# Optimization experiments

Hardware: AMD Instinct MI355X
Metric: run time of the kernel (lower is better)

The kernel has to match this reference:

```python
import math
import jax, jax.numpy as jnp
from jax import lax

D_MODEL = 1024
BATCH = 16
SEQ = 4096
DEPTH = 1
DEC_BATCH = 8
DEC_SEQ = 16

CHUNK = 64
EPS = 1e-6
N_MOD = 6
HG_HEADS = 8
HG_DK = 128
HG_DV = D_MODEL // HG_HEADS
HG_WIDTH = HG_HEADS * HG_DV
HG_KW = HG_HEADS * HG_DK
SSM_EXPAND = 2
SSM_D_INNER = SSM_EXPAND * D_MODEL
SSM_HEADDIM = 64
SSM_HEADS = SSM_D_INNER // SSM_HEADDIM
SSM_GROUPS = 4
SSM_HPG = SSM_HEADS // SSM_GROUPS
SSM_STATE = 128
SSM_CONV = 4
SSM_XBC = SSM_D_INNER + 2 * SSM_GROUPS * SSM_STATE
IN_SIZES = (HG_KW, HG_KW, HG_WIDTH, HG_WIDTH, SSM_D_INNER, SSM_XBC, SSM_HEADS, D_MODEL, D_MODEL)
IN_COLS = sum(IN_SIZES)
PEER_HEADS = 8
PEER_NKEYS = 128
PEER_EXPERTS = PEER_NKEYS * PEER_NKEYS
PEER_TOPK = 16
PEER_DK = 256
PEER_DK_HALF = PEER_DK // 2
PEER_BLOCK = 256


def _rms(x):
    xf = x.astype(jnp.float32)
    return xf * lax.rsqrt(jnp.mean(xf * xf, axis=-1, keepdims=True) + EPS)


def _to_blocks(a, blk):
    b, t = a.shape[0], a.shape[1]
    return jnp.moveaxis(a.reshape((b, t // blk, blk) + a.shape[2:]), 1, 0)


def _from_blocks(a):
    n, b, l = a.shape[0], a.shape[1], a.shape[2]
    return jnp.moveaxis(a, 0, 1).reshape((b, n * l) + a.shape[3:])


def _gla_chunked(q, k, v, logf, s0, blk):
    causal = jnp.tril(jnp.ones((blk, blk), dtype=bool))[None, :, :, None, None]

    def step(s, inp):
        qb, kb, vb, gb = inp
        g = jnp.cumsum(gb, axis=1)
        decay = jnp.exp(jnp.where(causal, g[:, :, None] - g[:, None, :], -jnp.inf))
        att = jnp.einsum('bihk,bjhk,bijhk->bhij', qb, kb, decay)
        o = (jnp.einsum('bhij,bjhv->bihv', att, vb)
             + jnp.einsum('bihk,bhkv->bihv', qb * jnp.exp(g), s))
        g_last = g[:, -1]
        s = (jnp.exp(g_last)[..., None] * s
             + jnp.einsum('bjhk,bjhv->bhkv', kb * jnp.exp(g_last[:, None] - g), vb))
        return s, o

    s_fin, o = lax.scan(step, s0, (_to_blocks(q, blk), _to_blocks(k, blk),
                                   _to_blocks(v, blk), _to_blocks(logf, blk)))
    return _from_blocks(o), s_fin


def _ssd_chunked(x, dt, a_neg, bm, cm, s0, blk):
    bn, t = x.shape[0], x.shape[1]
    xg = x.reshape(bn, t, SSM_GROUPS, SSM_HPG, SSM_HEADDIM)
    dtg = dt.reshape(bn, t, SSM_GROUPS, SSM_HPG)
    ag = (dt * a_neg).reshape(bn, t, SSM_GROUPS, SSM_HPG)
    h0 = s0.reshape(bn, SSM_GROUPS, SSM_HPG, SSM_HEADDIM, SSM_STATE)
    causal = jnp.tril(jnp.ones((blk, blk), dtype=bool))

    def step(h, inp):
        xb, dtb, ab, bb, cb = inp
        acum = jnp.cumsum(ab, axis=1)
        ac = jnp.transpose(acum, (0, 2, 3, 1))
        dtt = jnp.transpose(dtb, (0, 2, 3, 1))
        seg = jnp.exp(jnp.where(causal, ac[..., :, None] - ac[..., None, :], -jnp.inf))
        cbm = jnp.einsum('bign,bjgn->bgij', cb, bb)
        w = cbm[:, :, None] * seg * dtt[..., None, :]
        y = (jnp.einsum('bgrij,bjgrp->bigrp', w, xb)
             + jnp.einsum('bign,bgrpn->bigrp', cb, h) * jnp.exp(acum)[..., None])
        a_last = ac[..., -1]
        wd = jnp.exp(a_last[..., None] - ac) * dtt
        h = (jnp.exp(a_last)[..., None, None] * h
             + jnp.einsum('bjgn,bgrj,bjgrp->bgrpn', bb, wd, xb))
        return h, y

    h_fin, y = lax.scan(step, h0, (_to_blocks(xg, blk), _to_blocks(dtg, blk), _to_blocks(ag, blk),
                                   _to_blocks(bm, blk), _to_blocks(cm, blk)))
    y = _from_blocks(y).reshape(bn, t, SSM_HEADS, SSM_HEADDIM)
    return y, h_fin.reshape(bn, SSM_HEADS, SSM_HEADDIM, SSM_STATE)


def _token_mixer(h, s_hg, s_ssm, conv_buf, lb, w_in, hg_norm_w, conv_w, conv_b, dt_bias, a_log,
                 ssm_d, ssm_norm_w, w_branch_a, w_branch_b, w_out):
    f32 = jnp.float32
    bn, t = h.shape[0], h.shape[1]
    blk = min(CHUNK, t)
    proj = h @ w_in
    cuts = []
    acc = 0
    for s in IN_SIZES[:-1]:
        acc += s
        cuts.append(acc)
    q_r, f_r, i_r, g_r, z, xbc, dt_r, ga_r, gb_r = jnp.split(proj, cuts, axis=-1)

    q = jax.nn.silu(q_r.astype(f32)).reshape(bn, t, HG_HEADS, HG_DK)
    ff = f_r.astype(f32)
    logf = jnp.log(lb + (1.0 - lb) * jax.nn.sigmoid(ff)).reshape(bn, t, HG_HEADS, HG_DK)
    k = ((1.0 - lb) * jax.nn.sigmoid(-ff)).reshape(bn, t, HG_HEADS, HG_DK)
    v = i_r.astype(f32).reshape(bn, t, HG_HEADS, HG_DV)
    o, s_hg_new = _gla_chunked(q, k, v, logf, s_hg.astype(f32), blk)
    o = (_rms(o) * hg_norm_w.astype(f32).reshape(HG_HEADS, HG_DV)).reshape(bn, t, HG_WIDTH)
    o = (o * jax.nn.silu(g_r.astype(f32))).astype(h.dtype)
    pa = o @ w_branch_a

    xp = jnp.concatenate([conv_buf.astype(xbc.dtype), xbc], axis=1)
    conv_new = xp[:, xp.shape[1] - (SSM_CONV - 1):]
    xc = conv_b + xp[:, 0:t] * conv_w[0]
    for j in range(1, SSM_CONV):
        xc = xc + xp[:, j:j + t] * conv_w[j]
    xc = jax.nn.silu(xc.astype(f32))
    xs, bm, cm = jnp.split(xc, [SSM_D_INNER, SSM_D_INNER + SSM_GROUPS * SSM_STATE], axis=-1)
    xs = xs.reshape(bn, t, SSM_HEADS, SSM_HEADDIM)
    bm = bm.reshape(bn, t, SSM_GROUPS, SSM_STATE)
    cm = cm.reshape(bn, t, SSM_GROUPS, SSM_STATE)
    dt = jax.nn.softplus(dt_r.astype(f32) + dt_bias.astype(f32))
    a_neg = -jnp.exp(a_log.astype(f32))
    y, s_ssm_new = _ssd_chunked(xs, dt, a_neg, bm, cm, s_ssm.astype(f32), blk)
    y = y + ssm_d.astype(f32)[:, None] * xs
    y = y.reshape(bn, t, SSM_D_INNER) * jax.nn.silu(z.astype(f32))
    y = _rms(y.reshape(bn, t, SSM_GROUPS, SSM_D_INNER // SSM_GROUPS)).reshape(bn, t, SSM_D_INNER)
    y = (y * ssm_norm_w.astype(f32)).astype(h.dtype)
    pb = y @ w_branch_b

    merged = jax.nn.sigmoid(ga_r) * pa + jax.nn.sigmoid(gb_r) * pb
    return (merged @ w_out, s_hg_new.astype(s_hg.dtype), s_ssm_new.astype(s_ssm.dtype),
            conv_new.astype(conv_buf.dtype))


def _peer(h, wq, keys1, keys2, u, v):
    f32 = jnp.float32
    bn, t, d = h.shape
    n = bn * t
    blk = min(PEER_BLOCK, n)
    pad = (-n) % blk
    tok = jnp.pad(h.reshape(n, d), ((0, pad), (0, 0))).reshape(-1, blk, d)
    k1 = keys1.astype(f32)
    k2 = keys2.astype(f32)

    def one(tb):
        q = (tb @ wq).astype(f32).reshape(blk, PEER_HEADS, 2, PEER_DK_HALF)
        s1 = jnp.einsum('thd,hkd->thk', q[:, :, 0], k1)
        s2 = jnp.einsum('thd,hkd->thk', q[:, :, 1], k2)
        v1, i1 = lax.top_k(s1, PEER_TOPK)
        v2, i2 = lax.top_k(s2, PEER_TOPK)
        cand = (v1[..., :, None] + v2[..., None, :]).reshape(blk, PEER_HEADS, PEER_TOPK * PEER_TOPK)
        cidx = (i1[..., :, None] * PEER_NKEYS + i2[..., None, :]).reshape(blk, PEER_HEADS, PEER_TOPK * PEER_TOPK)
        sv, si = lax.top_k(cand, PEER_TOPK)
        eidx = jnp.take_along_axis(cidx, si, axis=-1)
        gw = jax.nn.softmax(sv, axis=-1)
        ue = jnp.take(u, eidx, axis=0)
        act = jax.nn.gelu(jnp.einsum('td,thed->the', tb, ue).astype(f32), approximate=False)
        ve = jnp.take(v, eidx, axis=0)
        return jnp.einsum('the,thed->td', (gw * act).astype(tb.dtype), ve)

    out = lax.map(one, tok).reshape(-1, d)[:n]
    return out.reshape(bn, t, d)


def _layer(x, c, s_hg, s_ssm, conv_buf, lb, w_ada, b_ada, norm1_w, w_in, hg_norm_w, conv_w, conv_b,
           dt_bias, a_log, ssm_d, ssm_norm_w, w_branch_a, w_branch_b, w_out, norm2_w,
           peer_wq, peer_keys1, peer_keys2, peer_u, peer_v):
    mod = (jax.nn.silu(c) @ w_ada + b_ada)[:, None, :]
    sh1, sc1, g1, sh2, sc2, g2 = jnp.split(mod, N_MOD, axis=-1)
    h = (_rms(x) * norm1_w * (1.0 + sc1) + sh1).astype(x.dtype)
    mix, s_hg_new, s_ssm_new, conv_new = _token_mixer(
        h, s_hg, s_ssm, conv_buf, lb, w_in, hg_norm_w, conv_w, conv_b, dt_bias, a_log,
        ssm_d, ssm_norm_w, w_branch_a, w_branch_b, w_out)
    x = x + g1 * mix
    h2 = (_rms(x) * norm2_w * (1.0 + sc2) + sh2).astype(x.dtype)
    x = x + g2 * _peer(h2, peer_wq, peer_keys1, peer_keys2, peer_u, peer_v)
    return x, s_hg_new, s_ssm_new, conv_new


def setup_inputs(seed: int = 0) -> dict:
    key = jax.random.key(seed)
    ks = jax.random.split(key, 32)
    nrm = jax.random.normal
    f32 = jnp.float32
    dt0 = jnp.exp(jax.random.uniform(ks[14], (DEPTH, SSM_HEADS), minval=math.log(1e-3), maxval=math.log(1e-1)))
    return {
        'x_prompt': nrm(ks[0], (BATCH, SEQ, D_MODEL), f32),
        'x_sample': nrm(ks[1], (DEC_BATCH, DEC_SEQ, D_MODEL), f32),
        'c_prompt': nrm(ks[2], (BATCH, D_MODEL), f32),
        'c_sample': nrm(ks[3], (DEC_BATCH, D_MODEL), f32),
        'state_hgrn': 0.5 * nrm(ks[4], (DEPTH, DEC_BATCH, HG_HEADS, HG_DK, HG_DV), f32),
        'state_ssm': 0.1 * nrm(ks[5], (DEPTH, DEC_BATCH, SSM_HEADS, SSM_HEADDIM, SSM_STATE), f32),
        'state_conv': nrm(ks[6], (DEPTH, DEC_BATCH, SSM_CONV - 1, SSM_XBC), f32),
        'w_ada': 0.3 * D_MODEL ** -0.5 * nrm(ks[7], (DEPTH, D_MODEL, N_MOD * D_MODEL), f32),
        'b_ada': 0.02 * nrm(ks[8], (DEPTH, N_MOD * D_MODEL), f32),
        'norm1_w': 1.0 + 0.02 * nrm(ks[9], (DEPTH, D_MODEL), f32),
        'w_in': D_MODEL ** -0.5 * nrm(ks[10], (DEPTH, D_MODEL, IN_COLS), f32),
        'hgrn_lower_bounds': 0.1 * nrm(ks[11], (DEPTH + 1, HG_KW), f32),
        'hgrn_norm_w': 1.0 + 0.02 * nrm(ks[12], (DEPTH, HG_WIDTH), f32),
        'conv_w': SSM_CONV ** -0.5 * nrm(ks[13], (DEPTH, SSM_CONV, SSM_XBC), f32),
        'conv_b': 0.02 * nrm(ks[15], (DEPTH, SSM_XBC), f32),
        'dt_bias': dt0 + jnp.log(-jnp.expm1(-dt0)),
        'a_log': jnp.log(jax.random.uniform(ks[16], (DEPTH, SSM_HEADS), minval=1.0, maxval=16.0)),
        'ssm_d': 1.0 + 0.02 * nrm(ks[17], (DEPTH, SSM_HEADS), f32),
        'ssm_norm_w': 1.0 + 0.02 * nrm(ks[18], (DEPTH, SSM_D_INNER), f32),
# ... rest of the reference not shown
```

## Files before the change

### kernel.hip

```cpp
#include <hip/hip_runtime.h>
#include <hip/hip_cooperative_groups.h>
#include <hip/hip_fp16.h>
#include <cstdio>
namespace cg = cooperative_groups;

#define LAS __attribute__((address_space(3)))
typedef unsigned short bf16_t;
typedef short bf16x8 __attribute__((ext_vector_type(8)));
typedef float f32x4 __attribute__((ext_vector_type(4)));
typedef unsigned u32x4 __attribute__((ext_vector_type(4)));
typedef unsigned u32x2 __attribute__((ext_vector_type(2)));
typedef __bf16 bf2_t __attribute__((ext_vector_type(2)));

constexpr int NP = 65536, NS = 128, NR = NP + NS, MP = 65792;
constexpr int LDS_BYTES = 163840;

constexpr size_t WS_WHG = 0;
constexpr size_t WS_WSS = WS_WHG + (size_t)4096 * 1024 * 2;
constexpr size_t WS_WG  = WS_WSS + (size_t)5376 * 1024 * 2;
constexpr size_t WS_WA  = WS_WG + (size_t)2048 * 1024 * 2;
constexpr size_t WS_WB  = WS_WA + (size_t)1024 * 1024 * 2;
constexpr size_t WS_WO  = WS_WB + (size_t)1024 * 2048 * 2;
constexpr size_t WS_WQ  = WS_WO + (size_t)1024 * 1024 * 2;
constexpr size_t WS_K1  = WS_WQ + (size_t)2048 * 1024 * 2;
// ... 878 lines not shown
            const int hh_ = h0 + mhh;
            float* sout = s < 16 ? p.out + OFF_SSMP + (size_t)(s * 32 + hh_) * 8192 : p.out + OFF_SSMS + (size_t)((s - 16) * 32 + hh_) * 8192;
            (void)sout;
#pragma unroll
            for (int nn = 0; nn < 2; ++nn)
#pragma unroll
                for (int pt = 0; pt < 4; ++pt) {
                    const int nt = 2 * mw + nn;
                    if (s >= 16) Hs[nn][pt] = *(const f32x4*)(p.in[I_SSSM] + (size_t)((s - 16) * 32 + hh_) * 8192 + (16 * pt + c) * 128 + 16 * nt + 4 * q);
                    else Hs[nn][pt] = (f32x4){0.f, 0.f, 0.f, 0.f};
                    u32x2 o; o.x = pk2(Hs[nn][pt][0], Hs[nn][pt][1]); o.y = pk2(Hs[nn][pt][2], Hs[nn][pt][3]);
                    *(LAS u32x2*)(SSD_HT(mhh) + (16 * pt + c) * SN + 16 * nt + 4 * q) = o;
                }
        }
        u32x4 nx0, nx1, nz0, nz1, nb0, nb1, nc0, nc1; float ndt;
#define SSD_LOAD(CHK) do { const int _rb = row0 + (CHK) * 64; const int _l0 = (CHK) * 64; \
            const bf16_t* _r0 = P + (size_t)(_rb + lrow) * 5120; const bf16_t* _r1 = _r0 + (size_t)32 * 5120; \
            const bool _ok0 = _l0 + lrow < T, _ok1 = _l0 + lrow + 32 < T; \
            const int _xo = h0 * 64 + 8 * lcg, _bo = 4096 + grp * 128 + 8 * lcg; \
            nz0 = _ok0 ? *(const u32x4*)(_r0 + _xo) : zero4; nx0 = _ok0 ? *(const u32x4*)(_r0 + 2048 + _xo) : zero4; \
            nb0 = _ok0 ? *(const u32x4*)(_r0 + _bo) : zero4; nc0 = _ok0 ? *(const u32x4*)(_r0 + _bo + 512) : zero4; \
            nz1 = _ok1 ? *(const u32x4*)(_r1 + _xo) : zero4; nx1 = _ok1 ? *(const u32x4*)(_r1 + 2048 + _xo) : zero4; \
            nb1 = _ok1 ? *(const u32x4*)(_r1 + _bo) : zero4; nc1 = _ok1 ? *(const u32x4*)(_r1 + _bo + 512) : zero4; \
            ndt = (w < 2 && _l0 + lane < T) ? DT[(size_t)(_rb + lane) * 32 + h0 + w] : 0.f; } while (0)
        SSD_LOAD(0);
        for (int chk = 0; chk < nch; ++chk) {
            const int rbase = row0 + chk * 64;
            const u32x4 cx0 = nx0, cx1 = nx1, cz0 = nz0, cz1 = nz1, cb0 = nb0, cb1 = nb1, cc0 = nc0, cc1 = nc1; const float cdt = ndt;
            if (w < 2) {
                float ar = cdt * a_neg;
#pragma unroll
                for (int d = 1; d < 64; d <<= 1) { const float v = __shfl_up(ar, d); if (lane >= d) ar += v; }
                const float al = __shfl(ar, 63);
                SSD_DTV(w)[lane] = cdt; SSD_ACU(w)[lane] = ar; SSD_WDV(w)[lane] = __expf(al - ar) * cdt; SSD_EAV(w)[lane] = __expf(ar);
            }
            __syncthreads();
            {
                const float wd0 = SSD_WDV(lhh)[lrow], wd1 = SSD_WDV(lhh)[lrow + 32];
                u32x4 xh0, xh1;
#pragma unroll
                for (int j = 0; j < 4; ++j) { xh0[j] = pk2(bflo(cx0[j]) * wd0, bfhi(cx0[j]) * wd0); xh1[j] = pk2(bflo(cx1[j]) * wd1, bfhi(cx1[j]) * wd1); }
                *(LAS u32x4*)(SSD_XS(lhh) + lrow * SJ + 8 * lcl) = cx0; *(LAS u32x4*)(SSD_XS(lhh) + (lrow + 32) * SJ + 8 * lcl) = cx1;
                *(LAS u32x4*)(SSD_XH(lhh) + lrow * SJ + 8 * lcl) = xh0; *(LAS u32x4*)(SSD_XH(lhh) + (lrow + 32) * SJ + 8 * lcl) = xh1;
                *(LAS u32x4*)(Bm + lrow * SN + 8 * lcg) = cb0; *(LAS u32x4*)(Bm + (lrow + 32) * SN + 8 * lcg) = cb1;
                *(LAS u32x4*)(Cm + lrow * SN + 8 * lcg) = cc0; *(LAS u32x4*)(Cm + (lrow + 32) * SN + 8 * lcg) = cc1;
            }
            if (chk + 1 < nch) SSD_LOAD(chk + 1);
            __syncthreads();
            {
                const int jt = w >> 1;
#pragma unroll
                for (int u = 0; u < 2; ++u) {
                    const int it = 2 * (w & 1) + u; f32x4 a = {0.f, 0.f, 0.f, 0.f};
#pragma unroll
                    for (int ks = 0; ks < 4; ++ks) {
                        const bf16x8 af = *(const LAS bf16x8*)(Bm + (16 * jt + c) * SN + 32 * ks + 8 * q);
                        const bf16x8 bf = *(const LAS bf16x8*)(Cm + (16 * it + c) * SN + 32 * ks + 8 * q);
                        a = mfma16(af, bf, a);
                    }
                    const int i = 16 * it + c, j0 = 16 * jt + 4 * q;
#pragma unroll
                    for (int hh = 0; hh < 2; ++hh) {
                        const float ai = SSD_ACU(hh)[i];
                        float wv[4];
#pragma unroll
                        for (int r = 0; r < 4; ++r) { const int j = j0 + r; wv[r] = j <= i ? a[r] * __expf(ai - SSD_ACU(hh)[j]) * SSD_DTV(hh)[j] : 0.f; }
                        u32x2 o; o.x = pk2(wv[0], wv[1]); o.y = pk2(wv[2], wv[3]);
                        *(LAS u32x2*)(SSD_WM(hh) + i * SJ + j0) = o;
                    }
                }
            }
            __syncthreads();
            {
                const int it = mw;
                bf16x8 wf[2], cf[4];
#pragma unroll
                for (int ks = 0; ks < 2; ++ks) wf[ks] = *(const LAS bf16x8*)(SSD_WM(mhh) + (16 * it + c) * SJ + 32 * ks + 8 * q);
#pragma unroll
                for (int ks = 0; ks < 4; ++ks) cf[ks] = *(const LAS bf16x8*)(Cm + (16 * it + c) * SN + 32 * ks + 8 * q);
                const f32x4 ea = *(const LAS f32x4*)(SSD_EAV(mhh) + 16 * it + 4 * q);
#pragma unroll
                for (int pt = 0; pt < 4; ++pt) {
                    f32x4 Y1 = {0.f, 0.f, 0.f, 0.f}, Y2 = {0.f, 0.f, 0.f, 0.f};
                    { bf16x8 xf0 = tr_frag(SSD_XS(mhh), SJ, 0, 16 * pt, lane), xf1 = tr_frag(SSD_XS(mhh), SJ, 32, 16 * pt, lane); LDS_DRAIN2(xf0, xf1);
                      Y1 = mfma16(wf[0], xf0, Y1); Y1 = mfma16(wf[1], xf1, Y1); }
#pragma unroll
                    for (int ks = 0; ks < 4; ++ks) Y2 = mfma16(cf[ks], *(const LAS bf16x8*)(SSD_HT(mhh) + (16 * pt + c) * SN + 32 * ks + 8 * q), Y2);
#pragma unroll
                    for (int r = 0; r < 4; ++r) SSD_YS(mhh)[(16 * it + 4 * q + r) * SY + 16 * pt + c] = Y1[r] + ea[r] * Y2[r];
                }
            }
            {
                const float el = SSD_EAV(mhh)[63];
#pragma unroll
                for (int nn = 0; nn < 2; ++nn) {
                    const int nt = 2 * mw + nn;
                    bf16x8 bt[2];
#pragma unroll
                    for (int ks = 0; ks < 2; ++ks) bt[ks] = tr_frag(Bm, SN, 32 * ks, 16 * nt, lane);
                    LDS_DRAIN2(bt[0], bt[1]);
#pragma unroll
                    for (int pt = 0; pt < 4; ++pt) {
                        Hs[nn][pt] = Hs[nn][pt] * el;
                        { bf16x8 xf0 = tr_frag(SSD_XH(mhh), SJ, 0, 16 * pt, lane), xf1 = tr_frag(SSD_XH(mhh), SJ, 32, 16 * pt, lane); LDS_DRAIN2(xf0, xf1);
                          Hs[nn][pt] = mfma16(bt[0], xf0, Hs[nn][pt]); Hs[nn][pt] = mfma16(bt[1], xf1, Hs[nn][pt]); }
                    }
                }
            }
            __syncthreads();
#pragma unroll
            for (int nn = 0; nn < 2; ++nn)
#pragma unroll
                for (int pt = 0; pt < 4; ++pt) {
                    u32x2 o; o.x = pk2(Hs[nn][pt][0], Hs[nn][pt][1]); o.y = pk2(Hs[nn][pt][2], Hs[nn][pt][3]);
                    *(LAS u32x2*)(SSD_HT(mhh) + (16 * pt + c) * SN + 16 * (2 * mw + nn) + 4 * q) = o;
                }
#pragma unroll
            for (int hr = 0; hr < 2; ++hr) {
                const int rr = lrow + 32 * hr;
                if (chk * 64 + rr < T) {
                    const u32x4 xv = hr ? cx1 : cx0, zv = hr ? cz1 : cz0;
                    const f32x4 y0 = *(const LAS f32x4*)(SSD_YS(lhh) + rr * SY + 8 * lcl), y1 = *(const LAS f32x4*)(SSD_YS(lhh) + rr * SY + 8 * lcl + 4);
                    float o[8];
#pragma unroll
                    for (int e = 0; e < 8; ++e) {
                        const float y = (e < 4 ? y0[e & 3] : y1[e & 3]) + Dl * bf2f(elem16(xv, e));
                        o[e] = y * siluf_(bf2f(elem16(zv, e)));
                    }
                    u32x4 ov; ov.x = pk2(o[0], o[1]); ov.y = pk2(o[2], o[3]); ov.z = pk2(o[4], o[5]); ov.w = pk2(o[6], o[7]);
                    *(u32x4*)(P + (size_t)(rbase + rr) * 5120 + h0 * 64 + 8 * lcg) = ov;
                }
            }
        }
#undef SSD_LOAD
        {
            const int hh_ = h0 + mhh;
            float* sout = s < 16 ? p.out + OFF_SSMP + (size_t)(s * 32 + hh_) * 8192 : p.out + OFF_SSMS + (size_t)((s - 16) * 32 + hh_) * 8192;
#pragma unroll
            for (int nn = 0; nn < 2; ++nn)
#pragma unroll
                for (int pt = 0; pt < 4; ++pt) *(f32x4*)(sout + (16 * pt + c) * 128 + 16 * (2 * mw + nn) + 4 * q) = Hs[nn][pt];
        }
        __syncthreads();
    }
#undef SSD_HT
#undef SSD_XS
#undef SSD_XH
#undef SSD_WM
#undef SSD_YS
#undef SSD_DTV
#undef SSD_ACU
#undef SSD_WDV
#undef SSD_EAV
}

__device__ void ynorm_phase(const Params& p) {
    const int t_ = otid(), w = t_ >> 6, lane = t_ & 63;
    bf16_t* P = (bf16_t*)(p.ws + WS_P);
    bf16_t* YN = (bf16_t*)p.out;
    const int nwaves = gridDim.x * 8;
    for (int r0 = blockIdx.x * 8 + w; r0 < NR; r0 += nwaves * 2) {
        u32x4 v[2][4];
#pragma unroll
        for (int k = 0; k < 2; ++k) {
            const int r = r0 + k * nwaves; const int rr = r < NR ? r : r0;
#pragma unroll
            for (int g = 0; g < 4; ++g) v[k][g] = *(const u32x4*)(P + (size_t)rr * 5120 + g * 512 + lane * 8);
        }
        float ss[2][4];
#pragma unroll
        for (int k = 0; k < 2; ++k)
#pragma unroll
            for (int g = 0; g < 4; ++g) {
                float s_ = 0.f;
#pragma unroll
                for (int j = 0; j < 4; ++j) { const float a = bflo(v[k][g][j]), b = bfhi(v[k][g][j]); s_ += a * a + b * b; }
                ss[k][g] = s_;
            }
#pragma unroll
        for (int d = 32; d >= 1; d >>= 1) {
#pragma unroll
            for (int k = 0; k < 2; ++k)
#pragma unroll
                for (int g = 0; g < 4; ++g) ss[k][g] += __shfl_xor(ss[k][g], d);
        }
#pragma unroll
        for (int k = 0; k < 2; ++k) {
            const int r = r0 + k * nwaves;
            if (r < NR) {
#pragma unroll
                for (int g = 0; g < 4; ++g) {
                    const float rs = rsqrtf(ss[k][g] * (1.f / 512.f) + 1e-6f);
                    const float* nw = p.in[I_SSMNW] + g * 512 + lane * 8;
                    const f32x4 n0 = *(const f32x4*)nw, n1 = *(const f32x4*)(nw + 4);
                    u32x4 o;
                    o.x = pk2(bflo(v[k][g][0]) * rs * n0[0], bfhi(v[k][g][0]) * rs * n0[1]); o.y = pk2(bflo(v[k][g][1]) * rs * n0[2], bfhi(v[k][g][1]) * rs * n0[3]);
                    o.z = pk2(bflo(v[k][g][2]) * rs * n1[0], bfhi(v[k][g][2]) * rs * n1[1]); o.w = pk2(bflo(v[k][g][3]) * rs * n1[2], bfhi(v[k][g][3]) * rs * n1[3]);
                    *(u32x4*)(YN + (size_t)r * 2048 + g * 512 + lane * 8) = o;
                }
            }
        }
    }
}

__device__ __forceinline__ int f2key(float f) { const int b = __float_as_int(f); return b ^ ((b >> 31) & 0x7FFFFFFF); }
__device__ __forceinline__ float key2f(int k) { return __int_as_float(k ^ ((k >> 31) & 0x7FFFFFFF)); }
#define TOPK_INSERT(arr, x) do { int _x = (x); _Pragma("unroll") for (int _i = 0; _i < 16; ++_i) { const int _hi = max(arr[_i], _x); _x = min(arr[_i], _x); arr[_i] = _hi; } } while (0)

__constant__ unsigned char c_cand[52] = {
    0x00, 0x01, 0x02, 0x03, 0x04, 0x05, 0x06, 0x07, 0x08, 0x09, 0x0A, 0x0B, 0x0C, 0x0D, 0x0E, 0x0F,
    0x10, 0x11, 0x12, 0x13, 0x14, 0x15, 0x16, 0x17, 0x20, 0x21, 0x22, 0x23, 0x24, 0x30, 0x31, 0x32, 0x33,
    0x40, 0x41, 0x42, 0x50, 0x51, 0x60, 0x61, 0x70, 0x71, 0x80, 0x90, 0xA0, 0xB0, 0xC0, 0xD0, 0xE0, 0xF0, 0x00, 0x00};

__device__ __forceinline__ void merge16(int (&t)[16], int xr) {
    int b[16];
#pragma unroll
    for (int i = 0; i < 16; ++i) b[i] = __shfl_xor(t[15 - i], xr);
#pragma unroll
    for (int i = 0; i < 16; ++i) t[i] = max(t[i], b[i]);
#pragma unroll
    for (int s = 8; s >= 1; s >>= 1)
#pragma unroll
        for (int i = 0; i < 16; ++i)
            if ((i & s) == 0) { const int hi = max(t[i], t[i + s]), lo = min(t[i], t[i + s]); t[i] = hi; t[i + s] = lo; }
}

__device__ void route_phase(const Params& p, LAS unsigned char* lds) {
    const int t = otid(), w = t >> 6, lane = t & 63, q = lane >> 4, c = lane & 15;
    LAS float* sc = (LAS float*)(lds + w * 16640);
    LAS int* il = (LAS int*)sc;
    LAS float* vl = sc + 544;
    const bf16_t* Qb = (const bf16_t*)(p.ws + WS_P + P_QB);
    const bf16_t* K1 = (const bf16_t*)(p.ws + WS_K1); const bf16_t* K2 = (const bf16_t*)(p.ws + WS_K2);
    int* EIDX = (int*)(p.ws + WS_P + P_EIDX); float* GW = (float*)(p.ws + WS_P + P_GW);
    const int nunits = (NR / 16) * 8;
    const int tok = lane >> 2, hf = (lane >> 1) & 1, sub = lane & 1, cj = lane & 3;
    for (int u = blockIdx.x * 8 + w; u < nunits; u += gridDim.x * 8) {
        const int tg = u >> 3, h = u & 7, r0 = tg * 16;
        int top[16];
#pragma unroll
        for (int i = 0; i < 16; ++i) top[i] = (int)0x80000000;
        {
            const bf16_t* sp = Qb + (size_t)(r0 + tok) * 2048 + h * 256 + hf * 128 + sub * 64;
            u32x4 sv[8];
#pragma unroll
            for (int j8 = 0; j8 < 8; ++j8) sv[j8] = *(const u32x4*)(sp + 8 * j8);
#pragma unroll
            for (int j8 = 0; j8 < 8; ++j8)
#pragma unroll
                for (int e = 0; e < 8; ++e) {
                    const unsigned hw = (e & 1) ? (sv[j8][e >> 1] >> 16) : (sv[j8][e >> 1] & 0xFFFFu);
                    const float v = __half2float(__ushort_as_half((unsigned short)hw));
                    const int key = (f2key(v) & ~127) | (sub * 64 + 8 * j8 + e);
                    TOPK_INSERT(top, key);
                }
        }
        merge16(top, 1);
        asm volatile("s_waitcnt lgkmcnt(0)" ::: "memory");
        if (sub == 0) {
            const int lst = lane >> 1;
#pragma unroll
            for (int i = 0; i < 16; ++i) { il[lst * 17 + i] = top[i] & 127; vl[lst * 17 + i] = key2f(top[i] & ~127); }
        }
        asm volatile("s_waitcnt lgkmcnt(0)" ::: "memory");
        int ft[16];
#pragma unroll
        for (int i = 0; i < 16; ++i) ft[i] = (int)0x80000000;
#pragma unroll
        for (int m = 0; m < 13; ++m) {
            const int n = 4 * m + cj; const bool okc = n < 50;
            const int code = c_cand[okc ? n : 0];
            const float v = vl[(tok * 2) * 17 + (code >> 4)] + vl[(tok * 2 + 1) * 17 + (code & 15)];
            const int key = okc ? ((f2key(v) & ~255) | code) : (int)0x80000000;
            TOPK_INSERT(ft, key);
        }
        merge16(ft, 1); merge16(ft, 2);
        {
            float ev[16]; float sum = 0.f; const float mx = key2f(ft[0] & ~255);
#pragma unroll
            for (int i = 0; i < 16; ++i) { ev[i] = __expf(key2f(ft[i] & ~255) - mx); sum += ev[i]; }
            const float inv = 1.f / sum;
            if (cj == 0) {
                int ei[16];
#pragma unroll
                for (int i = 0; i < 16; ++i) { const int code = ft[i] & 255; ei[i] = il[(tok * 2) * 17 + (code >> 4)] * 128 + il[(tok * 2 + 1) * 17 + (code & 15)]; ev[i] *= inv; }
                int* ep = EIDX + ((size_t)(r0 + tok) * 8 + h) * 16; float* gp = GW + ((size_t)(r0 + tok) * 8 + h) * 16;
#pragma unroll
                for (int i = 0; i < 4; ++i) { *(int4*)(ep + 4 * i) = make_int4(ei[4 * i], ei[4 * i + 1], ei[4 * i + 2], ei[4 * i + 3]); *(float4*)(gp + 4 * i) = make_float4(ev[4 * i], ev[4 * i + 1], ev[4 * i + 2], ev[4 * i + 3]); }
            }
        }
        asm volatile("s_waitcnt lgkmcnt(0)" ::: "memory");
    }
}

typedef float f32x2 __attribute__((ext_vector_type(2)));
__device__ __forceinline__ void fp8x16_to_f32(const u32x4 q, float (&f)[16]) {
#pragma unroll
    for (int j = 0; j < 4; ++j) {
        const f32x2 lo = __builtin_amdgcn_cvt_pk_f32_fp8((int)q[j], false), hi = __builtin_amdgcn_cvt_pk_f32_fp8((int)q[j], true);
        f[4 * j] = lo.x; f[4 * j + 1] = lo.y; f[4 * j + 2] = hi.x; f[4 * j + 3] = hi.y;
    }
}

__device__ void expert_phase(const Params& p) {
    const int t_ = otid(), w = t_ >> 6, lane = t_ & 63;
    const bf16_t* H = (const bf16_t*)(p.ws + WS_H);
    const unsigned char* U8 = (const unsigned char*)(p.ws + WS_U); const unsigned char* V8 = (const unsigned char*)(p.ws + WS_V);
    const int* EIDX = (const int*)(p.ws + WS_P + P_EIDX); const float* GW = (const float*)(p.ws + WS_P + P_GW);
    const float* X1 = (const float*)(p.ws + WS_P + P_X1);
    const float* mod = (const float*)(p.ws + WS_MOD);
    const int xi = (lane >> 3) & 7;
    for (int r = blockIdx.x * 8 + w; r < NR; r += gridDim.x * 8) {
        const bf16_t* hr = H + (size_t)r * 1024 + lane * 16;
        const u32x4 ha = *(const u32x4*)hr, hb = *(const u32x4*)(hr + 8);
        float hf[16];
#pragma unroll
        for (int j = 0; j < 4; ++j) { hf[2 * j] = bflo(ha[j]); hf[2 * j + 1] = bfhi(ha[j]); hf[8 + 2 * j] = bflo(hb[j]); hf[8 + 2 * j + 1] = bfhi(hb[j]); }
        const int e0 = EIDX[(size_t)r * 128 + lane], e1 = EIDX[(size_t)r * 128 + 64 + lane];
        const float g0 = GW[(size_t)r * 128 + lane], g1 = GW[(size_t)r * 128 + 64 + lane];
        float out[16];
#pragma unroll
        for (int i = 0; i < 16; ++i) out[i] = 0.f;
#pragma unroll 1
        for (int jb = 0; jb < 16; ++jb) {
            const int esel = jb < 8 ? e0 : e1; const float gsel = jb < 8 ? g0 : g1;
            const int jbase = (jb * 8) & 63;
            u32x4 uq[8], vq[8];
#pragma unroll
            for (int x = 0; x < 8; ++x) {
                const int e = __builtin_amdgcn_readlane(esel, jbase + x);
                uq[x] = *(const u32x4*)(U8 + (size_t)e * 1024 + lane * 16);
                vq[x] = *(const u32x4*)(V8 + (size_t)e * 1024 + lane * 16);
            }
            const float glane = __shfl(gsel, jbase + xi);
            float d[8];
#pragma unroll
            for (int x = 0; x < 8; ++x) {
                float uf[16]; fp8x16_to_f32(uq[x], uf);
                float a = 0.f;
#pragma unroll
                for (int k = 0; k < 16; ++k) a += hf[k] * uf[k];
                d[x] = a;
            }
            float d4[4], d2[2], d1;
            {
                const bool up = (lane & 32) != 0;
#pragma unroll
                for (int i = 0; i < 4; ++i) { const float send = up ? d[i] : d[4 + i], keep = up ? d[4 + i] : d[i]; d4[i] = keep + __shfl_xor(send, 32); }
            }
            {
                const bool up = (lane & 16) != 0;
#pragma unroll
                for (int i = 0; i < 2; ++i) { const float send = up ? d4[i] : d4[2 + i], keep = up ? d4[2 + i] : d4[i]; d2[i] = keep + __shfl_xor(send, 16); }
            }
            {
                const bool up = (lane & 8) != 0;
                const float send = up ? d2[0] : d2[1], keep = up ? d2[1] : d2[0]; d1 = keep + __shfl_xor(send, 8);
            }
            d1 += __shfl_xor(d1, 4); d1 += __shfl_xor(d1, 2); d1 += __shfl_xor(d1, 1);
            const float a = d1 * (1.f / 512.f);
            const float cwl = 0.5f * a * (1.f + erff(a * 0.70710678118f)) * glane;
#pragma unroll
            for (int x = 0; x < 8; ++x) {
                const float cw = __int_as_float(__builtin_amdgcn_readlane(__float_as_int(cwl), 8 * x));
                float vf[16]; fp8x16_to_f32(vq[x], vf);
#pragma unroll
                for (int k = 0; k < 16; ++k) out[k] += cw * vf[k];
            }
        }
        const float* g2 = mod + row_seq(r) * 6144 + 5120;
        const float* xr = X1 + (size_t)r * 1024;
        float x2[16]; float ss = 0.f;
#pragma unroll
        for (int j4 = 0; j4 < 4; ++j4) {
            const int cc = lane * 16 + j4 * 4;
            const f32x4 xv = *(const f32x4*)(xr + cc), gv = *(const f32x4*)(g2 + cc);
#pragma unroll
            for (int j = 0; j < 4; ++j) { const float v = xv[j] + gv[j] * out[j4 * 4 + j] * (1.f / 32.f); x2[j4 * 4 + j] = v; ss += v * v; }
        }
        ss = wave_sum(ss);
        const float rs = rsqrtf(ss * (1.f / 1024.f) + 1e-6f);
#pragma unroll
        for (int j4 = 0; j4 < 4; ++j4) {
            const int cc = lane * 16 + j4 * 4;
            const f32x4 fw = *(const f32x4*)(p.in[I_FNW] + cc);
            f32x4 o;
#pragma unroll
            for (int j = 0; j < 4; ++j) o[j] = x2[j4 * 4 + j] * rs * fw[j];
            *(f32x4*)(p.out + OFF_Y + (size_t)r * 1024 + cc) = o;
        }
    }
}

constexpr int N_PHASES = 16;

__global__ __launch_bounds__(512, 2) void mega(Params p) {
    extern __shared__ __attribute__((aligned(16))) unsigned char shm[];
    LAS unsigned char* lds = (LAS unsigned char*)shm;
    cg::grid_group grid = cg::this_grid();
    volatile LAS unsigned* xst = (volatile LAS unsigned*)(lds + LDS_BYTES - 16);
    if (otid() == 0) { xst[0] = 0u; xst[1] = 0u; xst[2] = 0u; xst[3] = 0u; }
    __syncthreads();
    const XcdBarrier xb = xcd_barrier_post((unsigned*)(p.ws + WS_BAR), xst);
    unsigned char* ws = p.ws;
    bf16_t* Pb = (bf16_t*)(ws + WS_P);
    bf16_t* Hb = (bf16_t*)(ws + WS_H);
    bf16_t* PA = (bf16_t*)p.out;
    const bf16_t* YN = (const bf16_t*)p.out;
    bf16_t* PB2 = (bf16_t*)(ws + WS_PB);
    const int split_b = (int)gridDim.x > 128 ? 6 * ((int)gridDim.x - 128) : 0;
#ifdef REP_MASK
    bool rep_done = false;
#endif
    for (int ph = p.ph_lo; ph < p.ph_hi; ++ph) {
        GemmArgs g; Epi E; bool is_gemm = false;
        E.mode = 0; E.dst = nullptr; E.ldc = 0; E.dt = (float*)(ws + WS_DT); E.dt_bias = p.in[I_DTB]; E.pa = PA; E.pb = PB2; E.ldpb = 1024;
        E.lbp = p.in[I_LB]; E.xp = p.in[I_XP]; E.xs = p.in[I_XS]; E.mod = (const float*)(ws + WS_MOD); E.x1 = (float*)(ws + WS_P + P_X1);
        g.M = NP; g.lda = 1024; g.K = 1024; g.A = Hb; g.Bt = nullptr; g.N = 0; g.oG = (int)gridDim.x; g.oC = (int)blockIdx.x; g.oBase = 0; g.oLimit = 0x7fffffff;
        bool do_mini = true;
        switch (ph) {
            case 0: prep_phase(p, lds); break;
            case 1: norm_phase(p, 0); break;
            case 2: is_gemm = true; g.Bt = (const bf16_t*)(ws + WS_WSS); g.N = 5376; E.mode = 1; E.dst = Pb; E.ldc = 5120; break;
            case 3: conv_phase(p, xb); break;
            case 4: ssd_phase(p, lds); break;
            case 5: ynorm_phase(p); break;
            case 6: is_gemm = true; g.Bt = (const bf16_t*)(ws + WS_WHG); g.N = 4096; E.mode = 4; E.dst = Pb; E.ldc = 4096; break;
            case 7:
                if ((int)blockIdx.x < 192) gla_phase(p, lds);
                if ((int)blockIdx.x >= 128 && (int)gridDim.x > 128) {
                    is_gemm = true; do_mini = false; g.A = YN; g.lda = 2048; g.K = 2048; g.Bt = (const bf16_t*)(ws + WS_WB); g.N = 1024; E.mode = 0; E.dst = PB2; E.ldc = 1024;
                    g.oG = (int)gridDim.x - 128; g.oC = (int)blockIdx.x - 128; g.oBase = 0; g.oLimit = split_b;
                }
                break;
            case 8: is_gemm = true; g.A = YN; g.lda = 2048; g.K = 2048; g.Bt = (const bf16_t*)(ws + WS_WB); g.N = 1024; E.mode = 0; E.dst = PB2; E.ldc = 1024; g.oBase = split_b; break;
            case 9: is_gemm = true; g.A = (const bf16_t*)(ws + WS_P + P_OBUF); g.Bt = (const bf16_t*)(ws + WS_WA); g.N = 1024; E.mode = 0; E.dst = PA; E.ldc = 1024; break;
            case 10: is_gemm = true; g.Bt = (const bf16_t*)(ws + WS_WG); g.N = 2048; E.mode = 2; break;
            case 11: is_gemm = true; g.A = PA; g.Bt = (const bf16_t*)(ws + WS_WO); g.N = 1024; E.mode = 3; break;
            case 12: norm_phase(p, 1); break;
            case 13: is_gemm = true; g.Bt = (const bf16_t*)(ws + WS_WQ); g.N = 2048; E.mode = 5; E.dst = (bf16_t*)(ws + WS_P + P_QB); E.ldc = 2048; break;
            case 14: route_phase(p, lds); break;
            case 15: expert_phase(p); break;
            default: break;
        }
        if (is_gemm) { gemm_phase(lds, g, E); if (do_mini) mini_gemm(g, E); }
#ifdef REP_MASK
        if (((REP_MASK >> ph) & 1) && !rep_done) { rep_done = true; --ph; grid.sync(); continue; }
        rep_done = false;
#endif
        if (ph + 1 < p.ph_hi) { if (ph == 0) grid.sync(); else xcd_barrier(xb); }
    }
}

extern "C" void kernel_launch(void* const* d_in, const int* in_sizes, int n_in, void* d_out, int out_size, void* d_ws, size_t ws_size, hipStream_t stream) {
    static int grid_blocks = 0;
    if (grid_blocks == 0) {
        if (n_in != 29 || ws_size < WS_END) { fprintf(stderr, "kernel_launch: unexpected n_in %d / ws_size %zu (need %zu)\n", n_in, ws_size, (size_t)WS_END); grid_blocks = -1; return; }
        int dev = 0, cus = 0, per_cu = 0;
        hipGetDevice(&dev);
        hipDeviceGetAttribute(&cus, hipDeviceAttributeMultiprocessorCount, dev);
        if (hipFuncSetAttribute((const void*)mega, hipFuncAttributeMaxDynamicSharedMemorySize, LDS_BYTES) != hipSuccess) { fprintf(stderr, "kernel_launch: hipFuncSetAttribute failed\n"); }
        if (hipOccupancyMaxActiveBlocksPerMultiprocessor(&per_cu, (const void*)mega, 512, LDS_BYTES) != hipSuccess || per_cu < 1) { fprintf(stderr, "kernel_launch: occupancy query gave %d\n", per_cu); per_cu = 1; }
        (void)hipGetLastError();
        grid_blocks = cus * per_cu;
    }
    if (grid_blocks < 0) return;
    if (hipMemsetAsync((char*)d_ws + WS_BAR, 0, 16384, stream) != hipSuccess) { fprintf(stderr, "kernel_launch: memset of the barrier words failed\n"); return; }
    Params p{};
    for (int i = 0; i < 29; ++i) p.in[i] = (const float*)d_in[i];
    p.out = (float*)d_out; p.ws = (unsigned char*)d_ws;
#ifdef MULTI_LAUNCH
    for (int ph = 0; ph < N_PHASES; ++ph) {
        p.ph_lo = ph; p.ph_hi = ph + 1;
        hipLaunchKernelGGL(mega, dim3(grid_blocks), dim3(512), LDS_BYTES, stream, p);
    }
#else
    p.ph_lo = 0; p.ph_hi = N_PHASES;
    void* args[] = {&p};
    hipError_t e = hipLaunchCooperativeKernel((const void*)mega, dim3(grid_blocks), dim3(512), args, LDS_BYTES, stream);
    if (e != hipSuccess) fprintf(stderr, "cooperative launch failed: %s (grid %d)\n", hipGetErrorString(e), grid_blocks);
#endif
}
```

Baseline: 6.680 ms.

## Fuse PEER product-key routing into expert phase, dropping a grid barrier

Moves the per-token top-k selection over product-key scores (per-half top-16, candidate combination, softmax) into the expert phase, with each wave routing its own row in per-wave LDS. This removes the separate route phase, one grid-wide barrier, and the global write and read of expert indices and gate weights. In exchange, routing work now sits serially in front of each row's expert gathers and uses LDS scratch inside the expert loop.

```diff
diff --git a/kernel.hip b/kernel.hip
--- a/kernel.hip
+++ b/kernel.hip
@@ -1204,11 +1204,11 @@
     }
 }
 
-__device__ void expert_phase(const Params& p) {
+__device__ void expert_phase(const Params& p, LAS unsigned char* lds) {
     const int t_ = otid(), w = t_ >> 6, lane = t_ & 63;
     const bf16_t* H = (const bf16_t*)(p.ws + WS_H);
     const unsigned char* U8 = (const unsigned char*)(p.ws + WS_U); const unsigned char* V8 = (const unsigned char*)(p.ws + WS_V);
-    const int* EIDX = (const int*)(p.ws + WS_P + P_EIDX); const float* GW = (const float*)(p.ws + WS_P + P_GW);
+    const bf16_t* SC = (const bf16_t*)(p.ws + WS_P + P_QB);
     const float* X1 = (const float*)(p.ws + WS_P + P_X1);
     const float* mod = (const float*)(p.ws + WS_MOD);
     const int xi = (lane >> 3) & 7;
@@ -1218,8 +1218,64 @@
         float hf[16];
 #pragma unroll
         for (int j = 0; j < 4; ++j) { hf[2 * j] = bflo(ha[j]); hf[2 * j + 1] = bfhi(ha[j]); hf[8 + 2 * j] = bflo(hb[j]); hf[8 + 2 * j + 1] = bfhi(hb[j]); }
-        const int e0 = EIDX[(size_t)r * 128 + lane], e1 = EIDX[(size_t)r * 128 + 64 + lane];
-        const float g0 = GW[(size_t)r * 128 + lane], g1 = GW[(size_t)r * 128 + 64 + lane];
+        int e0, e1; float g0, g1;
+        {
+            const int hd = lane >> 3, hf = (lane >> 2) & 1, qt = lane & 3, cj8 = lane & 7;
+            LAS int* il = (LAS int*)(lds + w * 4096);
+            LAS float* vl = (LAS float*)(il + 272);
+            LAS int* se = il + 544;
+            LAS float* sg = (LAS float*)(il + 672);
+            int top[16];
+#pragma unroll
+            for (int i = 0; i < 16; ++i) top[i] = (int)0x80000000;
+            {
+                const bf16_t* sp = SC + (size_t)r * 2048 + hd * 256 + hf * 128 + qt * 32;
+                u32x4 sv[4];
+#pragma unroll
+                for (int j8 = 0; j8 < 4; ++j8) sv[j8] = *(const u32x4*)(sp + 8 * j8);
+#pragma unroll
+                for (int j8 = 0; j8 < 4; ++j8)
+#pragma unroll
+                    for (int e = 0; e < 8; ++e) {
+                        const unsigned hw = (e & 1) ? (sv[j8][e >> 1] >> 16) : (sv[j8][e >> 1] & 0xFFFFu);
+                        const float v = __half2float(__ushort_as_half((unsigned short)hw));
+                        const int key = (f2key(v) & ~127) | (qt * 32 + 8 * j8 + e);
+                        TOPK_INSERT(top, key);
+                    }
+            }
+            merge16(top, 1); merge16(top, 2);
+            asm volatile("s_waitcnt lgkmcnt(0)" ::: "memory");
+            if (qt == 0) {
+                const int lst = hd * 2 + hf;
+#pragma unroll
+                for (int i = 0; i < 16; ++i) { il[lst * 17 + i] = top[i] & 127; vl[lst * 17 + i] = key2f(top[i] & ~127); }
+            }
+            asm volatile("s_waitcnt lgkmcnt(0)" ::: "memory");
+            int ft[16];
+#pragma unroll
+            for (int i = 0; i < 16; ++i) ft[i] = (int)0x80000000;
+#pragma unroll
+            for (int m = 0; m < 7; ++m) {
+                const int n = 8 * m + cj8; const bool okc = n < 50;
+                const int code = c_cand[okc ? n : 0];
+                const float v = vl[(hd * 2) * 17 + (code >> 4)] + vl[(hd * 2 + 1) * 17 + (code & 15)];
+                const int key = okc ? ((f2key(v) & ~255) | code) : (int)0x80000000;
+                TOPK_INSERT(ft, key);
+            }
+            merge16(ft, 1); merge16(ft, 2); merge16(ft, 4);
+            float ev[16]; float sum = 0.f; const float mx = key2f(ft[0] & ~255);
+#pragma unroll
+            for (int i = 0; i < 16; ++i) { ev[i] = __expf(key2f(ft[i] & ~255) - mx); sum += ev[i]; }
+            const float inv = 1.f / sum;
+            if (cj8 == 0) {
+#pragma unroll
+                for (int i = 0; i < 16; ++i) { const int code = ft[i] & 255;
+                    se[hd * 16 + i] = il[(hd * 2) * 17 + (code >> 4)] * 128 + il[(hd * 2 + 1) * 17 + (code & 15)]; sg[hd * 16 + i] = ev[i] * inv; }
+            }
+            asm volatile("s_waitcnt lgkmcnt(0)" ::: "memory");
+            e0 = se[lane]; e1 = se[64 + lane]; g0 = sg[lane]; g1 = sg[64 + lane];
+            asm volatile("s_waitcnt lgkmcnt(0)" ::: "memory");
+        }
         float out[16];
 #pragma unroll
         for (int i = 0; i < 16; ++i) out[i] = 0.f;
@@ -1294,7 +1350,7 @@
     }
 }
 
-constexpr int N_PHASES = 16;
+constexpr int N_PHASES = 15;
 
 __global__ __launch_bounds__(512, 2) void mega(Params p) {
     extern __shared__ __attribute__((aligned(16))) unsigned char shm[];
@@ -1341,8 +1397,7 @@
             case 11: is_gemm = true; g.A = PA; g.Bt = (const bf16_t*)(ws + WS_WO); g.N = 1024; E.mode = 3; break;
             case 12: norm_phase(p, 1); break;
             case 13: is_gemm = true; g.Bt = (const bf16_t*)(ws + WS_WQ); g.N = 2048; E.mode = 5; E.dst = (bf16_t*)(ws + WS_P + P_QB); E.ldc = 2048; break;
-            case 14: route_phase(p, lds); break;
-            case 15: expert_phase(p); break;
+            case 14: expert_phase(p, lds); break;
             default: break;
         }
         if (is_gemm) { gemm_phase(lds, g, E); if (do_mini) mini_gemm(g, E); }
```

After: 6.454 ms. 3.4% less time.
